# Performance work log

Measured on AMD Instinct MI355X. Metric: run time of the kernel, lower is better.

## Reference

```python
"""Hybrid decoder trunk: DEPTH layers, each one pre-RMSNorm parallel-head-group mixer sub-layer.

Inputs:  x (BATCH, SEQ, D_MODEL) f32, mem (BATCH, N_MEM, D_MODEL) f32, positions (BATCH, SEQ) int32,
         per-layer parameters stacked on a leading DEPTH axis.
Output:  (BATCH, SEQ, D_MODEL) residual stream after DEPTH layers.

Per layer: h = RMSNorm(x); one combined input projection of h whose columns are partitioned into
  [attn q | attn k | attn v | attn gate | ssm u | ssm gate | xattn q | xattn gate];
  group A: causal sliding-window GQA (window 128) with QK-norm, rotary and learned per-head sinks,
           evaluated on banded 128-blocks (each query block sees its own and the previous key block);
  group B: S5-style complex-diagonal SSM, 16-channel groups each driving a 64-dim complex state
           (ZOH discretisation, associative scan), y = Re(C h) + D u, GELU, GLU;
  group C: 4-head cross-attention into the memory tokens (QK-norm, position free);
  each group output * SiLU(its gate); concatenation over groups -> one output projection -> residual add.
"""
import math
import jax, jax.numpy as jnp
from jax import lax
import numpy as np

D_MODEL = 1024
BATCH = 8
SEQ = 4096
DEPTH = 4

EPS = 1e-6
ROPE_THETA = 10000.0
NEG_INF = -1e30
HEAD_DIM = 64
N_Q_HEADS = 8
N_KV_HEADS = 2
GQA_GROUP = N_Q_HEADS // N_KV_HEADS
WINDOW = 128
BLOCK = 128
ATTN_WIDTH = N_Q_HEADS * HEAD_DIM
KV_WIDTH = N_KV_HEADS * HEAD_DIM
SSM_CH = 16
SSM_GROUPS = 32
SSM_STATE = 64
SSM_WIDTH = SSM_GROUPS * SSM_CH
N_MEM = 256
X_HEADS = 4
X_HEAD_DIM = 128
X_WIDTH = X_HEADS * X_HEAD_DIM

MIX_WIDTH = ATTN_WIDTH + SSM_WIDTH + X_WIDTH
SPLIT_SIZES = (ATTN_WIDTH, KV_WIDTH, KV_WIDTH, ATTN_WIDTH, SSM_WIDTH, SSM_WIDTH, X_WIDTH, X_WIDTH)
IN_WIDTH = sum(SPLIT_SIZES)
SPLIT_POINTS = tuple(int(v) for v in np.cumsum(SPLIT_SIZES)[:-1])


def _rms(x, g):
    xf = x.astype(jnp.float32)
    y = xf * lax.rsqrt(jnp.mean(xf * xf, axis=-1, keepdims=True) + EPS)
    return (y * g.astype(jnp.float32)).astype(x.dtype)


def _rope(x, pos):
    half = x.shape[-1] // 2
    inv = ROPE_THETA ** (-jnp.arange(half, dtype=jnp.float32) / half)
    ang = pos.astype(jnp.float32)[..., None] * inv
    cos = jnp.cos(ang)[:, :, None, :]
    sin = jnp.sin(ang)[:, :, None, :]
    xf = x.astype(jnp.float32)
    x1, x2 = xf[..., :half], xf[..., half:]
    out = jnp.concatenate([x1 * cos - x2 * sin, x2 * cos + x1 * sin], axis=-1)
    return out.astype(x.dtype)


def _sliding_window_attn(q, k, v, sinks):
    b, s = q.shape[0], q.shape[1]
    nb = s // BLOCK
    qb = q.reshape(b, nb, BLOCK, N_KV_HEADS, GQA_GROUP, HEAD_DIM)
    kb = k.reshape(b, nb, BLOCK, N_KV_HEADS, HEAD_DIM)
    vb = v.reshape(b, nb, BLOCK, N_KV_HEADS, HEAD_DIM)
    zk = jnp.zeros_like(kb[:, :1])
    kk = jnp.concatenate([jnp.concatenate([zk, kb[:, :-1]], axis=1), kb], axis=2)
    vv = jnp.concatenate([jnp.concatenate([zk, vb[:, :-1]], axis=1), vb], axis=2)
    scale = 1.0 / math.sqrt(HEAD_DIM)
    sc = jnp.einsum('bnqhgd,bnkhd->bnhgqk', qb, kk).astype(jnp.float32) * scale
    i = jnp.arange(BLOCK)[:, None]
    j = jnp.arange(2 * BLOCK)[None, :]
    band = (j >= i + BLOCK - WINDOW + 1) & (j <= i + BLOCK)
    first = (jnp.arange(nb) > 0)[:, None, None] | (j >= BLOCK)[None]
    valid = band[None] & first
    sc = jnp.where(valid[None, :, None, None], sc, NEG_INF)
    sink = sinks.astype(jnp.float32).reshape(N_KV_HEADS, GQA_GROUP)[None, None, :, :, None, None]
    m = jnp.maximum(jnp.max(sc, axis=-1, keepdims=True), sink)
    p = jnp.exp(sc - m)
    p = p / (jnp.sum(p, axis=-1, keepdims=True) + jnp.exp(sink - m))
    o = jnp.einsum('bnhgqk,bnkhd->bnqhgd', p.astype(v.dtype), vv)
    return o.reshape(b, s, ATTN_WIDTH)


def _ssm_scan_combine(e1, e2):
    a1r, a1i, b1r, b1i = e1
    a2r, a2i, b2r, b2i = e2
    return (a1r * a2r - a1i * a2i,
            a1r * a2i + a1i * a2r,
            a2r * b1r - a2i * b1i + b2r,
            a2r * b1i + a2i * b1r + b2i)


def _s5(u, lam_re, lam_im, log_dt, b_re, b_im, c_re, c_im, d_skip, w_glu, b_glu):
    b, s = u.shape[0], u.shape[1]
    f32 = jnp.float32
    uf = u.astype(f32).reshape(b, s, SSM_GROUPS, SSM_CH)
    lr, li = lam_re.astype(f32), lam_im.astype(f32)
    dt = jnp.exp(log_dt.astype(f32))[:, None]
    mag = jnp.exp(lr * dt)
    ar, ai = mag * jnp.cos(li * dt), mag * jnp.sin(li * dt)
    den = lr * lr + li * li
    fr = ((ar - 1.0) * lr + ai * li) / den
    fi = (ai * lr - (ar - 1.0) * li) / den
    br, bi = b_re.astype(f32), b_im.astype(f32)
    bbr = fr[..., None] * br - fi[..., None] * bi
    bbi = fr[..., None] * bi + fi[..., None] * br
    xr = jnp.einsum('bsgc,gpc->bsgp', uf, bbr)
    xi = jnp.einsum('bsgc,gpc->bsgp', uf, bbi)
    a_r = jnp.broadcast_to(ar[None, None], (1, s, SSM_GROUPS, SSM_STATE))
    a_i = jnp.broadcast_to(ai[None, None], (1, s, SSM_GROUPS, SSM_STATE))
    _, _, hr, hi = lax.associative_scan(_ssm_scan_combine, (a_r, a_i, xr, xi), axis=1)
    y = (jnp.einsum('bsgp,gcp->bsgc', hr, c_re.astype(f32))
         - jnp.einsum('bsgp,gcp->bsgc', hi, c_im.astype(f32)))
    y = (y + d_skip.astype(f32).reshape(SSM_GROUPS, SSM_CH) * uf).reshape(b, s, SSM_WIDTH)
    y = jax.nn.gelu(y)
    y = y * jax.nn.sigmoid(y @ w_glu.astype(f32) + b_glu.astype(f32))
    return y.astype(u.dtype)


def _mem_cross_attn(q, k, v):
    b, s = q.shape[0], q.shape[1]
    sc = jnp.einsum('bshd,bmhd->bhsm', q, k).astype(jnp.float32) / math.sqrt(X_HEAD_DIM)
    p = jax.nn.softmax(sc, axis=-1)
    o = jnp.einsum('bhsm,bmhd->bshd', p.astype(v.dtype), v)
    return o.reshape(b, s, X_WIDTH)


def setup_inputs(seed: int = 0) -> dict:
    key = jax.random.key(seed)
    ks = jax.random.split(key, 24)
    f32 = jnp.float32
    nrm = lambda k, shape, std: jax.random.normal(k, shape, f32) * std
    x = nrm(ks[0], (BATCH, SEQ, D_MODEL), 1.0)
    mem = nrm(ks[1], (BATCH, N_MEM, D_MODEL), 1.0)
    offset = jax.random.randint(ks[2], (BATCH, 1), 0, 4096, dtype=jnp.int32)
    positions = offset + jnp.arange(SEQ, dtype=jnp.int32)[None, :]
    norm_g = 1.0 + nrm(ks[3], (DEPTH, D_MODEL), 0.02)
    w_in = nrm(ks[4], (DEPTH, D_MODEL, IN_WIDTH), D_MODEL ** -0.5)
    q_norm_g = 1.0 + nrm(ks[5], (DEPTH, HEAD_DIM), 0.02)
    k_norm_g = 1.0 + nrm(ks[6], (DEPTH, HEAD_DIM), 0.02)
    sinks = nrm(ks[7], (DEPTH, N_Q_HEADS), 0.5)
    lam_re = -0.5 + nrm(ks[8], (DEPTH, SSM_GROUPS, SSM_STATE), 0.01)
    lam_im = (math.pi * jnp.arange(SSM_STATE, dtype=f32))[None, None, :] + nrm(ks[9], (DEPTH, SSM_GROUPS, SSM_STATE), 0.01)
    log_dt = jax.random.uniform(ks[10], (DEPTH, SSM_GROUPS), f32, math.log(1e-3), math.log(1e-1))
    b_re = nrm(ks[11], (DEPTH, SSM_GROUPS, SSM_STATE, SSM_CH), (2.0 * SSM_CH) ** -0.5)
    b_im = nrm(ks[12], (DEPTH, SSM_GROUPS, SSM_STATE, SSM_CH), (2.0 * SSM_CH) ** -0.5)
    c_re = nrm(ks[13], (DEPTH, SSM_GROUPS, SSM_CH, SSM_STATE), (2.0 * SSM_STATE) ** -0.5)
    c_im = nrm(ks[14], (DEPTH, SSM_GROUPS, SSM_CH, SSM_STATE), (2.0 * SSM_STATE) ** -0.5)
    d_skip = nrm(ks[15], (DEPTH, SSM_WIDTH), 1.0)
    w_glu = nrm(ks[16], (DEPTH, SSM_WIDTH, SSM_WIDTH), SSM_WIDTH ** -0.5)
    b_glu = nrm(ks[17], (DEPTH, SSM_WIDTH), 0.02)
    mem_norm_g = 1.0 + nrm(ks[18], (DEPTH, D_MODEL), 0.02)
    w_mem_kv = nrm(ks[19], (DEPTH, D_MODEL, 2 * X_WIDTH), D_MODEL ** -0.5)
    xq_norm_g = 1.0 + nrm(ks[20], (DEPTH, X_HEAD_DIM), 0.02)
    xk_norm_g = 1.0 + nrm(ks[21], (DEPTH, X_HEAD_DIM), 0.02)
    w_out = nrm(ks[22], (DEPTH, MIX_WIDTH, D_MODEL), (MIX_WIDTH * 2.0 * DEPTH) ** -0.5)
    return {"x": x, "mem": mem, "positions": positions, "norm_g": norm_g, "w_in": w_in,
            "q_norm_g": q_norm_g, "k_norm_g": k_norm_g, "sinks": sinks,
            "lam_re": lam_re, "lam_im": lam_im, "log_dt": log_dt,
            "b_re": b_re, "b_im": b_im, "c_re": c_re, "c_im": c_im, "d_skip": d_skip,
            "w_glu": w_glu, "b_glu": b_glu, "mem_norm_g": mem_norm_g, "w_mem_kv": w_mem_kv,
            "xq_norm_g": xq_norm_g, "xk_norm_g": xk_norm_g, "w_out": w_out}


def reference(x, mem, positions, norm_g, w_in, q_norm_g, k_norm_g, sinks, lam_re, lam_im, log_dt,
              b_re, b_im, c_re, c_im, d_skip, w_glu, b_glu, mem_norm_g, w_mem_kv,
              xq_norm_g, xk_norm_g, w_out):
    b, s = x.shape[0], x.shape[1]
    for l in range(DEPTH):
        h = _rms(x, norm_g[l])
        z = h @ w_in[l]
        aq, ak, av, ag, su, sg, xq, xg = jnp.split(z, SPLIT_POINTS, axis=-1)
        aq = _rope(_rms(aq.reshape(b, s, N_Q_HEADS, HEAD_DIM), q_norm_g[l]), positions)
        ak = _rope(_rms(ak.reshape(b, s, N_KV_HEADS, HEAD_DIM), k_norm_g[l]), positions)
        av = av.reshape(b, s, N_KV_HEADS, HEAD_DIM)
        out_a = _sliding_window_attn(aq, ak, av, sinks[l]) * jax.nn.silu(ag)
        out_b = _s5(su, lam_re[l], lam_im[l], log_dt[l], b_re[l], b_im[l], c_re[l], c_im[l],
                    d_skip[l], w_glu[l], b_glu[l]) * jax.nn.silu(sg)
        mkv = _rms(mem, mem_norm_g[l]) @ w_mem_kv[l]
        mk, mv = jnp.split(mkv, 2, axis=-1)
        mk = _rms(mk.reshape(b, N_MEM, X_HEADS, X_HEAD_DIM), xk_norm_g[l])
        mv = mv.reshape(b, N_MEM, X_HEADS, X_HEAD_DIM)
        xq = _rms(xq.reshape(b, s, X_HEADS, X_HEAD_DIM), xq_norm_g[l])
        out_c = _mem_cross_attn(xq, mk, mv) * jax.nn.silu(xg)
        y = jnp.concatenate([out_a, out_b, out_c], axis=-1) @ w_out[l]
        x = x + y.astype(x.dtype)
    return x
```

## Files before the change

kernel.hip:

```cpp
#include <hip/hip_runtime.h>
#include <cstdio>
#include <stdint.h>
#include <math.h>

constexpr int D_MODEL = 1024, BATCH = 8, SEQ = 4096, DEPTH = 4, MTOK = BATCH * SEQ;
constexpr int HD = 64, NQH = 8, NKVH = 2, WINDOW = 128;
constexpr int SSM_CH = 16, SSM_G = 32, SSM_P = 64, SSM_W = 512, N_MEM = 256, XH = 4, XHD = 128;
constexpr int MIX_W = 1536, IN_W = 3328;
constexpr int ZQ = 0, ZK = 512, ZV = 640, ZG = 768, ZU = 1280, ZSG = 1792, ZXQ = 2304, ZXG = 2816;
constexpr float EPS = 1e-6f;

typedef unsigned short bf16_t;
__device__ __forceinline__ bf16_t f2bf(float f) { _Float16 h = (_Float16)f; return __builtin_bit_cast(unsigned short, h); }
__device__ __forceinline__ float bf2f(bf16_t h) { return (float)__builtin_bit_cast(_Float16, h); }
__device__ __forceinline__ float sigmoidf_(float x) { return __builtin_amdgcn_rcpf(1.f + __expf(-x)); }
__device__ __forceinline__ float siluf_(float x) { return x * sigmoidf_(x); }
__device__ __forceinline__ float gelu_tanh(float x) { const float c = 0.7978845608028654f; float u = c * (x + 0.044715f * x * x * x); return 0.5f * x * (1.f + tanhf(u)); }
__device__ __forceinline__ float wave_sum(float v) {
#pragma unroll
    for (int o = 1; o < 64; o <<= 1) v += __shfl_xor(v, o);
    return v;
}

constexpr size_t MiB = 1u << 20;
// ... 49 lines not shown
        (void)t.StaticOrder::next(full, u);
        u.c0 += 128 * (c & 1); u.half = 1; return true;
    }
};
struct SkipOrder : StaticOrder {
    int skip;
    __host__ __device__ void init2(int M, int N, int G_, int c_, int skip_) { init(M, N - BM, G_, c_); skip = skip_; }
    __host__ __device__ bool next(int i, Unit& u) const { if (!StaticOrder::next(i, u)) return false; if (u.pn >= skip) { u.pn += 1; u.c0 = u.pn * BM; } return true; }
};
struct DeferOrder {
    int nM, pn, G, c;
    __host__ __device__ void init(int M, int G_, int c_, int pn_) { nM = M / BM; G = G_; c = c_; pn = pn_; }
    __host__ __device__ bool next(int i, Unit& u) const { const int L = i * G + c; if (L >= nM) return false; u.pm = L; u.pn = pn; u.c0 = pn * BM; u.half = 0; return true; }
    __device__ __forceinline__ void a_ready(const Unit&) const {}
    __device__ __forceinline__ void done(const Unit&) const {}
};
struct MemTailOrder {
    int k, stride, nM, nwg;
    __host__ __device__ void init(int M, int N, int G, int c, int first) { nM = M / BM; nwg = nM * (N / BM); k = c - first; stride = G - first; }
    __host__ __device__ bool next(int i, Unit& u) const {
        if (k < 0) return false;
        const int L = i * stride + k; if (L >= nwg) return false;
        u.pm = L % nM; u.pn = L / nM; u.c0 = u.pn * BM; u.half = 0; return true;
    }
    __device__ __forceinline__ void a_ready(const Unit&) const {}
    __device__ __forceinline__ void done(const Unit&) const {}
};
__device__ __forceinline__ unsigned pk_f16(float lo, float hi) { f16x2 v = {(_Float16)lo, (_Float16)hi}; return __builtin_bit_cast(unsigned, v); }
__device__ __forceinline__ float h_lo(unsigned w) { return (float)__builtin_bit_cast(_Float16, (unsigned short)(w & 0xffffu)); }
__device__ __forceinline__ float h_hi(unsigned w) { return (float)__builtin_bit_cast(_Float16, (unsigned short)(w >> 16)); }

struct EpiZ {
    static constexpr bool PERM = true, AFTER_DRAIN = false;
    bf16_t* Z; const float* sumsq;
    __device__ __forceinline__ void operator()(const f32x4 (&acc)[2][2][4][2], const Unit& u, int wr, int wc, int fr, int fq) const {
        const int row0 = u.pm * BM + wr * 64 + fr, col0 = u.c0 + wc * 64 + 8 * fq; const bool full_w = !u.half;
#pragma unroll
        for (int ai = 0; ai < 2; ++ai)
#pragma unroll
            for (int m = 0; m < 4; ++m) { const int r = row0 + ai * HALF + m * 16;
                const f32x4* sp = (const f32x4*)(sumsq + (size_t)r * 16); const f32x4 s0 = sp[0], s1 = sp[1], s2 = sp[2], s3 = sp[3];
                const float ss = ((s0[0] + s0[1]) + (s0[2] + s0[3])) + ((s1[0] + s1[1]) + (s1[2] + s1[3])) + ((s2[0] + s2[1]) + (s2[2] + s2[3])) + ((s3[0] + s3[1]) + (s3[2] + s3[3]));
                const float rs = rsqrtf(ss * (1.f / D_MODEL) + EPS);
                bf16_t* rowp = Z + (size_t)r * IN_W + col0;
#pragma unroll
                for (int bj = 0; bj < 2; ++bj) { if (bj == 0 || full_w) { const f32x4 v0 = acc[ai][bj][m][0] * rs, v1 = acc[ai][bj][m][1] * rs;
                    u32x4 w; w.x = pk_f16(v0[0], v0[1]); w.y = pk_f16(v0[2], v0[3]); w.z = pk_f16(v1[0], v1[1]); w.w = pk_f16(v1[2], v1[3]);
                    *(u32x4*)(rowp + bj * 32) = w; } } }
    }
};
struct EpiGlu {
    static constexpr bool PERM = true, AFTER_DRAIN = false;
    const bf16_t* Y2; const bf16_t* Z; const float* bg; bf16_t* MIX;
    __device__ __forceinline__ void operator()(const f32x4 (&acc)[2][2][4][2], const Unit& u, int wr, int wc, int fr, int fq) const {
        const int row0 = u.pm * BM + wr * 64 + fr, col0 = u.c0 + wc * 64 + 8 * fq;
#pragma unroll
        for (int bj = 0; bj < 2; ++bj) { const int c = col0 + bj * 32;
            const f32x4 b0 = *(const f32x4*)(bg + c), b1 = *(const f32x4*)(bg + c + 4);
#pragma unroll
            for (int ai = 0; ai < 2; ++ai)
#pragma unroll
                for (int m = 0; m < 4; ++m) { const int r = row0 + ai * HALF + m * 16;
                    const u32x4 yv = *(const u32x4*)(Y2 + (size_t)r * SSM_W + c), sv = *(const u32x4*)(Z + (size_t)r * IN_W + ZSG + c);
                    const f32x4 a0 = acc[ai][bj][m][0] + b0, a1 = acc[ai][bj][m][1] + b1;
                    float o[8];
#pragma unroll
                    for (int j = 0; j < 4; ++j) { const unsigned yw = yv[j], sw = sv[j];
                        const float g0 = (j < 2) ? a0[2 * j] : a1[2 * j - 4], g1 = (j < 2) ? a0[2 * j + 1] : a1[2 * j - 3];
                        o[2 * j] = h_lo(yw) * sigmoidf_(g0) * siluf_(h_lo(sw)); o[2 * j + 1] = h_hi(yw) * sigmoidf_(g1) * siluf_(h_hi(sw)); }
                    u32x4 w; w.x = pk_f16(o[0], o[1]); w.y = pk_f16(o[2], o[3]); w.z = pk_f16(o[4], o[5]); w.w = pk_f16(o[6], o[7]);
                    *(u32x4*)(MIX + (size_t)r * MIX_W + 512 + c) = w; } }
    }
};
template <int MODE> struct EpiOut {
    static constexpr bool PERM = true, AFTER_DRAIN = false;
    const float* xin; float* xout; bf16_t* XB; float* sumsq;
    __device__ __forceinline__ void operator()(const f32x4 (&acc)[2][2][4][2], const Unit& u, int wr, int wc, int fr, int fq) const {
        const int row0 = u.pm * BM + wr * 64 + fr, col0 = u.c0 + wc * 64 + 8 * fq;
#pragma unroll
        for (int ai = 0; ai < 2; ++ai)
#pragma unroll
            for (int m = 0; m < 4; ++m) { const int r = row0 + ai * HALF + m * 16; const size_t off = (size_t)r * D_MODEL + col0; float ss = 0.f;
#pragma unroll
                for (int bj = 0; bj < 2; ++bj) { f32x4 x0, x1;
                    if (MODE == 0) { x0 = *(const f32x4*)(xin + off + bj * 32); x1 = *(const f32x4*)(xin + off + bj * 32 + 4); }
                    else { const u32x4 xv = *(const u32x4*)(XB + off + bj * 32); x0 = (f32x4){h_lo(xv.x), h_hi(xv.x), h_lo(xv.y), h_hi(xv.y)}; x1 = (f32x4){h_lo(xv.z), h_hi(xv.z), h_lo(xv.w), h_hi(xv.w)}; }
                    const f32x4 o0 = x0 + acc[ai][bj][m][0], o1 = x1 + acc[ai][bj][m][1];
                    if (MODE == 2) { *(f32x4*)(xout + off + bj * 32) = o0; *(f32x4*)(xout + off + bj * 32 + 4) = o1; }
                    else { u32x4 w; w.x = pk_f16(o0[0], o0[1]); w.y = pk_f16(o0[2], o0[3]); w.z = pk_f16(o1[0], o1[1]); w.w = pk_f16(o1[2], o1[3]); *(u32x4*)(XB + off + bj * 32) = w;
                        ss += ((o0[0] * o0[0] + o0[1] * o0[1]) + (o0[2] * o0[2] + o0[3] * o0[3])) + ((o1[0] * o1[0] + o1[1] * o1[1]) + (o1[2] * o1[2] + o1[3] * o1[3])); } }
                if (MODE != 2) { ss += __shfl_xor(ss, 16); ss += __shfl_xor(ss, 32);
                    if (fq == 0) sumsq[(size_t)r * 16 + (u.c0 >> 8) * 4 + wc] = ss; } }
    }
};
struct EpiMemF32 {
    static constexpr bool PERM = false, AFTER_DRAIN = false;
    float* C; int ldc; const float* rstd;
    __device__ __forceinline__ void operator()(const f32x4 (&acc)[2][2][4][2], const Unit& u, int wr, int wc, int fr, int fq) const {
        const int row0 = u.pm * BM + wr * 64 + fr, col0 = u.c0 + wc * 32 + 4 * fq;
#pragma unroll
        for (int ai = 0; ai < 2; ++ai)
#pragma unroll
// ... 157 lines not shown
      for (int idx = vcu * NTHREADS + tid; idx < MTOK * 32; idx += G * NTHREADS) { const int tok = idx >> 5, i = idx & 31;
          const float inv = powf(10000.0f, -(float)i / 32.0f); const float ang = (float)P.pos[tok] * inv; const double a = (double)ang;
          tab[tok * 64 + i] = f2bf((float)cos(a)); tab[tok * 64 + 32 + i] = f2bf((float)sin(a)); } }
}


typedef _Float16 f16x8 __attribute__((ext_vector_type(8)));
typedef float f32x16 __attribute__((ext_vector_type(16)));
__device__ __forceinline__ int crow(int r, int hi) { return (r & 3) + 8 * (r >> 2) + 4 * hi; }
__device__ __forceinline__ float hf(_Float16 h) { return (float)h; }
constexpr float LOG2E = 1.4426950408889634f;
__device__ __forceinline__ f16x8 pack8(const f32x16& p, int s) { f16x8 r;
#pragma unroll
    for (int j = 0; j < 8; ++j) r[j] = (_Float16)p[8 * s + j];
    return r; }


__device__ __forceinline__ void stage_tile(LAS unsigned char* st, int pitchB, int colOff, const f32x16& o, int c, int hi) {
#pragma unroll
    for (int r = 0; r < 16; ++r) *(LAS _Float16*)(st + crow(r, hi) * pitchB + (colOff + c) * 2) = (_Float16)o[r];
}
__device__ __forceinline__ float silu_fast(float x) { return x * __builtin_amdgcn_rcpf(1.f + __expf(-x)); }
constexpr int ATT_KF = 0, ATT_VF = 32768, ATT_ST = 65536;
__device__ __forceinline__ int opaque_tid() { int t = threadIdx.x; asm volatile("" : "+v"(t)); return t; }
__device__ __forceinline__ void attn_a_item(const Params& P, int layer, LAS unsigned char* lds, int item) {
    const int tid = opaque_tid(), lane = tid & 63, wave = __builtin_amdgcn_readfirstlane(tid >> 6);
    const int kvh = item & 1, blk = (item >> 1) & 31, b = item >> 6;
    const bf16_t* Z = (const bf16_t*)(P.ws + WS_Z); bf16_t* MIX = (bf16_t*)(P.ws + WS_MIX); const bf16_t* rope = (const bf16_t*)(P.ws + WS_ROPE);
    const float* kg = P.k_norm_g + layer * HD; const float* qg = P.q_norm_g + layer * HD;
    {
        const int key = tid >> 1, hh = tid & 1, tpos = blk * 128 - 128 + key; const bool valid = tpos >= 0;
        const int tok = b * SEQ + (valid ? tpos : 0);
        const bf16_t* zr = Z + (size_t)tok * IN_W;
        f16x8 x1[2], x2[2]; float ss = 0.f;
#pragma unroll
        for (int i = 0; i < 2; ++i) { const int c = 2 * hh + i; x1[i] = *(const f16x8*)(zr + ZK + kvh * HD + 8 * c); x2[i] = *(const f16x8*)(zr + ZK + kvh * HD + 32 + 8 * c);
#pragma unroll
            for (int j = 0; j < 8; ++j) { const float a = hf(x1[i][j]), c2 = hf(x2[i][j]); ss += a * a + c2 * c2; } }
        ss += __shfl_xor(ss, 1);
        const float rs = rsqrtf(ss * (1.f / HD) + EPS);
        const int kt = key >> 5, kl = key & 31;
#pragma unroll
        for (int i = 0; i < 2; ++i) { const int c = 2 * hh + i; f16x8 o1, o2;
#pragma unroll
            for (int j = 0; j < 8; ++j) { const int d = 8 * c + j; const float cs = bf2f(rope[(size_t)tok * 64 + d]), sn = bf2f(rope[(size_t)tok * 64 + 32 + d]);
                const float a = hf(x1[i][j]) * rs * kg[d], bb = hf(x2[i][j]) * rs * kg[32 + d];
                o1[j] = valid ? (_Float16)(a * cs - bb * sn) : (_Float16)0.f; o2[j] = valid ? (_Float16)(bb * cs + a * sn) : (_Float16)0.f; }
            { const int cc = c;     *(LAS f16x8*)(lds + ATT_KF + (((kt * 4 + (cc >> 1)) * 64) + kl + 32 * (cc & 1)) * 16) = o1; }
            { const int cc = c + 4; *(LAS f16x8*)(lds + ATT_KF + (((kt * 4 + (cc >> 1)) * 64) + kl + 32 * (cc & 1)) * 16) = o2; } }
        const int sK = kl >> 4, h2 = ((kl & 15) >> 2) & 1, jj = 4 * ((kl & 15) >> 3) + (kl & 3);
        LAS unsigned short* vb = (LAS unsigned short*)(lds + ATT_VF + ((((kt * 2 + hh) * 2 + sK) * 64) + 32 * h2) * 16 + 2 * jj);
#pragma unroll
        for (int i = 0; i < 4; ++i) { const v4u v = *(const v4u*)(zr + ZV + kvh * HD + 32 * hh + 8 * i);
#pragma unroll
            for (int j = 0; j < 8; ++j) { const unsigned wv = v[j >> 1]; vb[(8 * i + j) * 8] = valid ? (unsigned short)((j & 1) ? (wv >> 16) : (wv & 0xffffu)) : (unsigned short)0; } }
    }
    const int ql = lane & 31, hi = lane >> 5;
    f16x8 qfu[2][4];
#pragma unroll
    for (int ui = 0; ui < 2; ++ui) {
        const int head = 2 * (wave >> 2) + ui, w = wave & 3, hq = kvh * 4 + head;
        const int tq = b * SEQ + blk * 128 + 32 * w + ql;
        const bf16_t* zq = Z + (size_t)tq * IN_W + ZQ + hq * HD;
        f16x8 xq[4]; float ss = 0.f;
#pragma unroll
        for (int d0 = 0; d0 < 4; ++d0) { xq[d0] = *(const f16x8*)(zq + 16 * d0 + 8 * hi);
#pragma unroll
            for (int j = 0; j < 8; ++j) { const float a = hf(xq[d0][j]); ss += a * a; } }
        ss += __shfl_xor(ss, 32);
        const float rs = rsqrtf(ss * (1.f / HD) + EPS) * (0.125f * LOG2E);
#pragma unroll
        for (int d0 = 0; d0 < 2; ++d0)
#pragma unroll
            for (int j = 0; j < 8; ++j) { const int d = 16 * d0 + 8 * hi + j; const float cs = bf2f(rope[(size_t)tq * 64 + d]), sn = bf2f(rope[(size_t)tq * 64 + 32 + d]);
                const float a = hf(xq[d0][j]) * qg[d], bb = hf(xq[d0 + 2][j]) * qg[32 + d];
                qfu[ui][d0][j] = (_Float16)((a * cs - bb * sn) * rs); qfu[ui][d0 + 2][j] = (_Float16)((bb * cs + a * sn) * rs); }
    }
    __syncthreads();
#pragma unroll
    for (int ui = 0; ui < 2; ++ui) {
        const int head = 2 * (wave >> 2) + ui, w = wave & 3, hq = kvh * 4 + head;
        const f16x8* qf = qfu[ui];
        const int erow = lane >> 1, ehs = lane & 1; const size_t etok = (size_t)b * SEQ + blk * 128 + 32 * w + erow; const int ecol = hq * HD + 32 * ehs;
        v4u gv[4];
#pragma unroll
        for (int i = 0; i < 4; ++i) gv[i] = *(const v4u*)(Z + etok * IN_W + ZG + ecol + 8 * i);
        f32x16 p[5];
#pragma unroll
        for (int t = 0; t < 5; ++t) { const int kt = w + t; f32x16 acc = {};
#pragma unroll
            for (int d0 = 0; d0 < 4; ++d0) { const f16x8 kf = *(const LAS f16x8*)(lds + ATT_KF + ((kt * 4 + d0) * 64 + lane) * 16);
                acc = __builtin_amdgcn_mfma_f32_32x32x16_f16(kf, qf[d0], acc, 0, 0, 0); }
            p[t] = acc; }
        float mx = -INFINITY;
        int qlv = ql; asm volatile("" : "+v"(qlv));
#pragma unroll
        for (int t = 0; t < 5; ++t) { const bool tile_off = (blk == 0) && (w + t < 4);
#pragma unroll
            for (int r = 0; r < 16; ++r) { bool ok = !tile_off; if (t == 0) ok = ok && (crow(r, hi) > qlv); if (t == 4) ok = ok && (crow(r, hi) <= qlv);
                const float v = ok ? p[t][r] : -INFINITY; p[t][r] = v; mx = fmaxf(mx, v); } }
        mx = fmaxf(mx, __shfl_xor(mx, 32));
        const float sink2 = P.sinks[layer * NQH + hq] * LOG2E;
        mx = fmaxf(mx, sink2);
        float l = 0.f;
#pragma unroll
        for (int t = 0; t < 5; ++t)
#pragma unroll
            for (int r = 0; r < 16; ++r) { const float e = __builtin_amdgcn_exp2f(p[t][r] - mx); p[t][r] = e; l += e; }
        l += __shfl_xor(l, 32);
        l += __builtin_amdgcn_exp2f(sink2 - mx);
        const float linv = __builtin_amdgcn_rcpf(l);
        f32x16 o[2] = {};
#pragma unroll
        for (int t = 0; t < 5; ++t) { const int kt = w + t;
#pragma unroll
            for (int s2 = 0; s2 < 2; ++s2) { const f16x8 pa = pack8(p[t], s2);
#pragma unroll
                for (int db = 0; db < 2; ++db) { const f16x8 vf = *(const LAS f16x8*)(lds + ATT_VF + (((kt * 2 + db) * 2 + s2) * 64 + lane) * 16);
                    o[db] = __builtin_amdgcn_mfma_f32_32x32x16_f16(pa, vf, o[db], 0, 0, 0); } } }
        { LAS unsigned char* st = lds + ATT_ST + wave * 4608;
          stage_tile(st, 144, 0, o[0], ql, hi); stage_tile(st, 144, 32, o[1], ql, hi);
          const float li = __shfl(linv, erow);
#pragma unroll
          for (int i = 0; i < 4; ++i) { const v4u ov = *(const LAS v4u*)(st + erow * 144 + ehs * 64 + 16 * i); v4u w4;
#pragma unroll
              for (int j = 0; j < 4; ++j) w4[j] = pg8::pk_f16(pg8::h_lo(ov[j]) * li * silu_fast(pg8::h_lo(gv[i][j])), pg8::h_hi(ov[j]) * li * silu_fast(pg8::h_hi(gv[i][j])));
              *(v4u*)(MIX + etok * MIX_W + ecol + 8 * i) = w4; } }
    }
    __syncthreads();
}
__device__ __forceinline__ void phase_attn_a(const Params& P, int layer, LAS unsigned char* lds, int vcu, int G, int bx, bool defer) {
    if (defer) {
        if (bx < 128) attn_a_item(P, layer, lds, bx);
        else for (int j = 0; j < 3; ++j) attn_a_item(P, layer, lds, 128 + 3 * (bx - 128) + j);
        return; }
    for (int it = vcu; it < BATCH * 32 * NKVH; it += G) attn_a_item(P, layer, lds, it);
}

__device__ __forceinline__ void attn_c_item(const Params& P, int layer, LAS unsigned char* lds, int item) {
    const int tid = opaque_tid(), lane = tid & 63, wave = __builtin_amdgcn_readfirstlane(tid >> 6);
    const int sblk = item & 7, h = (item >> 3) & 3, b = item >> 5;
    const bf16_t* Z = (const bf16_t*)(P.ws + WS_Z); bf16_t* MIX = (bf16_t*)(P.ws + WS_MIX);
    const f16x8* KFg = (const f16x8*)(P.ws + WS_MK) + (size_t)((layer * BATCH + b) * XH + h) * (8 * 8 * 64);
    const f16x8* VFg = (const f16x8*)(P.ws + WS_MV) + (size_t)((layer * BATCH + b) * XH + h) * (8 * 4 * 2 * 64);
    const float* xqg = P.xq_norm_g + layer * XHD;
#pragma unroll
    for (int i = 0; i < 16; ++i) { const int f = wave * 16 + i; const f16x8* src = (f < 64 ? KFg + f * 64 : VFg + (f - 64) * 64) + lane;
        __builtin_amdgcn_global_load_lds((const unsigned*)src, (LAS unsigned*)(lds + f * 1024), 16, 0, 0); }
    asm volatile("s_waitcnt vmcnt(0)" ::: "memory");
    __syncthreads();
    const int ql = lane & 31, hi = lane >> 5;
    for (int ui = 0; ui < 2; ++ui) {
        const int qbase = b * SEQ + sblk * 512 + (wave * 2 + ui) * 32;
        const bf16_t* zq = Z + (size_t)(qbase + ql) * IN_W + ZXQ + h * XHD;
        f16x8 qf[8]; float ss = 0.f;
#pragma unroll
        for (int d0 = 0; d0 < 8; ++d0) { qf[d0] = *(const f16x8*)(zq + 16 * d0 + 8 * hi);
#pragma unroll
            for (int j = 0; j < 8; ++j) { const float a = hf(qf[d0][j]); ss += a * a; } }
// ... 19 lines not shown
                for (int r = 0; r < 16; ++r) mx = fmaxf(mx, p[t][r]);
            mx = fmaxf(mx, __shfl_xor(mx, 32));
            float l = 0.f;
#pragma unroll
            for (int t = 0; t < 4; ++t) {
#pragma unroll
                for (int r = 0; r < 16; ++r) { const float e = __builtin_amdgcn_exp2f(p[t][r] - mx); p[t][r] = e; l += e; }
                pa[hf2][t][0] = pack8(p[t], 0); pa[hf2][t][1] = pack8(p[t], 1); }
            l += __shfl_xor(l, 32);
            mh[hf2] = mx; lh[hf2] = l;
        }
        const float mm = fmaxf(mh[0], mh[1]); const float e0 = __builtin_amdgcn_exp2f(mh[0] - mm), e1 = __builtin_amdgcn_exp2f(mh[1] - mm);
        const float linv = __builtin_amdgcn_rcpf(lh[0] * e0 + lh[1] * e1); const float f0 = e0 * linv, f1 = e1 * linv;
#pragma unroll
        for (int db = 0; db < 4; ++db) { f32x16 o0 = {}, o1 = {};
#pragma unroll
            for (int t = 0; t < 4; ++t) {
#pragma unroll
                for (int s2 = 0; s2 < 2; ++s2) { o0 = __builtin_amdgcn_mfma_f32_32x32x16_f16(pa[0][t][s2], *(const LAS f16x8*)(lds + 65536 + (((t * 4 + db) * 2 + s2) * 64 + lane) * 16), o0, 0, 0, 0);
                    o1 = __builtin_amdgcn_mfma_f32_32x32x16_f16(pa[1][t][s2], *(const LAS f16x8*)(lds + 65536 + ((((4 + t) * 4 + db) * 2 + s2) * 64 + lane) * 16), o1, 0, 0, 0); }
                asm volatile("" ::: "memory"); }
            { LAS unsigned char* st = lds + 131072 + wave * 2560; const int erow = lane >> 1, ehs = lane & 1;
              const size_t tok = (size_t)qbase + erow; const int col = h * XHD + 32 * db + 16 * ehs;
              const v4u ga = *(const v4u*)(Z + tok * IN_W + ZXG + col), gb = *(const v4u*)(Z + tok * IN_W + ZXG + col + 8);
              const float g0 = __shfl(f0, erow), g1 = __shfl(f1, erow);
              stage_tile(st, 80, 0, o0, ql, hi);
              const v4u a0 = *(const LAS v4u*)(st + erow * 80 + ehs * 32), a1 = *(const LAS v4u*)(st + erow * 80 + ehs * 32 + 16);
              asm volatile("" ::: "memory");
              stage_tile(st, 80, 0, o1, ql, hi);
              const v4u b0 = *(const LAS v4u*)(st + erow * 80 + ehs * 32), b1 = *(const LAS v4u*)(st + erow * 80 + ehs * 32 + 16);
              v4u w0, w1;
#pragma unroll
              for (int j = 0; j < 4; ++j) {
                  w0[j] = pg8::pk_f16((pg8::h_lo(a0[j]) * g0 + pg8::h_lo(b0[j]) * g1) * silu_fast(pg8::h_lo(ga[j])), (pg8::h_hi(a0[j]) * g0 + pg8::h_hi(b0[j]) * g1) * silu_fast(pg8::h_hi(ga[j])));
                  w1[j] = pg8::pk_f16((pg8::h_lo(a1[j]) * g0 + pg8::h_lo(b1[j]) * g1) * silu_fast(pg8::h_lo(gb[j])), (pg8::h_hi(a1[j]) * g0 + pg8::h_hi(b1[j]) * g1) * silu_fast(pg8::h_hi(gb[j]))); }
              *(v4u*)(MIX + tok * MIX_W + 1024 + col) = w0; *(v4u*)(MIX + tok * MIX_W + 1024 + col + 8) = w1; }
            asm volatile("" ::: "memory"); }
    }
    __syncthreads();
}
__device__ __forceinline__ void phase_attn_c(const Params& P, int layer, LAS unsigned char* lds, int vcu, int G) {
    for (int it = vcu; it < BATCH * XH * 8; it += G) attn_c_item(P, layer, lds, it);
}
__device__ __forceinline__ void phase_memfin(const Params& P, int vcu, int G) {
    const int tid = opaque_tid(), lane = tid & 63, wave = __builtin_amdgcn_readfirstlane(tid >> 6);
    const float* mkv = (const float*)(P.ws + WS_Y2);
    for (int it = vcu * NWAVES + wave; it < DEPTH * BATCH * N_MEM; it += G * NWAVES) {
        const int l = it / (BATCH * N_MEM), row = it % (BATCH * N_MEM), b = row / N_MEM, key = row % N_MEM;
        const float* r = mkv + (size_t)row * (DEPTH * 1024) + l * 1024; const float* xkg = P.xk_norm_g + l * XHD;
        const int kt = key >> 5, kl = key & 31, sK = kl >> 4, h2 = ((kl & 15) >> 2) & 1, jj = 4 * ((kl & 15) >> 3) + (kl & 3);
        for (int h = 0; h < XH; ++h) {
            bf16_t* KF = (bf16_t*)(P.ws + WS_MK) + (size_t)((l * BATCH + b) * XH + h) * (8 * 8 * 64 * 8);
            bf16_t* VF = (bf16_t*)(P.ws + WS_MV) + (size_t)((l * BATCH + b) * XH + h) * (8 * 4 * 2 * 64 * 8);
            float v[2]; v[0] = r[h * XHD + lane]; v[1] = r[h * XHD + 64 + lane];
            const float s = wave_sum(v[0] * v[0] + v[1] * v[1]); const float rs = rsqrtf(s * (1.f / XHD) + EPS);
#pragma unroll
            for (int e = 0; e < 2; ++e) { const int d = lane + 64 * e;
                KF[(size_t)((kt * 8 + (d >> 4)) * 64 + kl + 32 * ((d >> 3) & 1)) * 8 + (d & 7)] = f2bf(v[e] * rs * xkg[d]);
                VF[(size_t)(((kt * 4 + (d >> 5)) * 2 + sK) * 64 + (d & 31) + 32 * h2) * 8 + jj] = f2bf(r[512 + h * XHD + d]); }
        }
    }
}


constexpr size_t SSMC_WE = 0, SSMC_WC = 64 * 1024, SSMC_KJ = 128 * 1024, SSMC_STRIDE = 144 * 1024;
constexpr size_t WS_A16 = WS_MISC + 128 * 1024;
__device__ __forceinline__ void ssm_consts_item(const Params& P, LAS unsigned char* lds, int item) {
    const int tid = opaque_tid(); const int l = item / SSM_G, g = item % SSM_G;
// ... 169 lines not shown
    if (threadIdx.x == 0) {
        unsigned* bar = b.bar;
        __builtin_amdgcn_s_waitcnt(0);
        unsigned nloc = b.st[0], nx = b.st[1];
        if (nloc == 0u) { xcd_barrier_complete(bar, b.x, nloc, nx); b.st[0] = nloc; b.st[1] = nx; }
        const unsigned old = xb_add(&bar[XB_XSUB(b.x)], 1u);
        const unsigned gen = old / nloc;
        if (old + 1u == (gen + 1u) * nloc) {
            __builtin_amdgcn_fence(__ATOMIC_RELEASE, "agent");
            asm volatile("s_waitcnt vmcnt(0)" ::: "memory");
            const unsigned og = xb_add(&bar[XB_TOP], 1u);
            const unsigned tg = og / nx;
            if (og + 1u == (tg + 1u) * nx) xb_add(&bar[XB_TOPGEN], 1u);
            else XB_SPIN(xb_ld(&bar[XB_TOPGEN]) == tg, bar);
            __builtin_amdgcn_fence(__ATOMIC_ACQUIRE, "agent");
            xb_add(&bar[XB_XGEN(b.x)], 1u);
            asm volatile("s_waitcnt vmcnt(0)" ::: "memory");
        } else {
            XB_SPIN(xb_ld(&bar[XB_XGEN(b.x)]) == gen, bar);
            __builtin_amdgcn_fence(__ATOMIC_ACQUIRE, "agent");
            asm volatile("s_waitcnt vmcnt(0)" ::: "memory");
        }
    }
    __syncthreads();
}
constexpr size_t WS_CTL = WS_MISC + 512 * 1024;
constexpr int CTL_BYTES = 16384;

constexpr int DEFER_TILE = 8;
__device__ __forceinline__ bool defer_mode(int layer, int G) { return layer > 0 && G == 256; }
__device__ __forceinline__ void run_inproj(const Params& P, int layer, LAS unsigned char* lds, int G, int bx) {
    unsigned char* ws = P.ws;
    pg8::Gemm g{(const bf16_t*)(ws + WS_XB), (const bf16_t*)(ws + WS_WIN) + (size_t)layer * IN_W * D_MODEL, MTOK, IN_W, D_MODEL};
    pg8::EpiZ E{(bf16_t*)(ws + WS_Z), (const float*)(ws + WS_SUMSQ)};
    if (defer_mode(layer, G)) { pg8::SkipOrder S; S.init2(g.M, g.N, G, bx, DEFER_TILE); pg8::gemm_phase<pg8::EpiZ, pg8::SkipOrder, true>(lds, g, S, E); }
    else { pg8::StaticOrder S; S.init(g.M, g.N, G, bx); pg8::gemm_phase<pg8::EpiZ, pg8::StaticOrder, true>(lds, g, S, E); }
}
__device__ __forceinline__ void run_inproj_tail(const Params& P, int layer, LAS unsigned char* lds, int G, int bx) {
    if (!defer_mode(layer, G)) return;
    unsigned char* ws = P.ws;
    pg8::Gemm g{(const bf16_t*)(ws + WS_XB), (const bf16_t*)(ws + WS_WIN) + (size_t)layer * IN_W * D_MODEL, MTOK, IN_W, D_MODEL};
    pg8::EpiZ E{(bf16_t*)(ws + WS_Z), (const float*)(ws + WS_SUMSQ)};
    pg8::DeferOrder S; S.init(g.M, G, bx, DEFER_TILE); pg8::gemm_phase<pg8::EpiZ, pg8::DeferOrder, true>(lds, g, S, E);
}
__device__ __forceinline__ void run_glu(const Params& P, int layer, LAS unsigned char* lds, int G, int bx) {
    unsigned char* ws = P.ws;
    pg8::Gemm g{(const bf16_t*)(ws + WS_Y2), (const bf16_t*)(ws + WS_WGLU) + (size_t)layer * SSM_W * SSM_W, MTOK, SSM_W, SSM_W}; pg8::StaticOrder S; S.init(g.M, g.N, G, bx);
    pg8::EpiGlu E{(const bf16_t*)(ws + WS_Y2), (const bf16_t*)(ws + WS_Z), P.b_glu + layer * SSM_W, (bf16_t*)(ws + WS_MIX)};
    pg8::gemm_phase<pg8::EpiGlu, pg8::StaticOrder, true>(lds, g, S, E);
}
__device__ __forceinline__ void run_outproj(const Params& P, int layer, LAS unsigned char* lds, int G, int bx) {
    unsigned char* ws = P.ws;
    pg8::Gemm g{(const bf16_t*)(ws + WS_MIX), (const bf16_t*)(ws + WS_WOUT) + (size_t)layer * D_MODEL * MIX_W, MTOK, D_MODEL, MIX_W}; pg8::StaticOrder S; S.init(g.M, g.N, G, bx);
    if (layer == 0) { pg8::EpiOut<0> E{P.x, P.out, (bf16_t*)(ws + WS_XB), (float*)(ws + WS_SUMSQ)}; pg8::gemm_phase<pg8::EpiOut<0>, pg8::StaticOrder, true>(lds, g, S, E); }
    else if (layer + 1 < DEPTH) { pg8::EpiOut<1> E{P.x, P.out, (bf16_t*)(ws + WS_XB), (float*)(ws + WS_SUMSQ)}; pg8::gemm_phase<pg8::EpiOut<1>, pg8::StaticOrder, true>(lds, g, S, E); }
    else { pg8::EpiOut<2> E{P.x, P.out, (bf16_t*)(ws + WS_XB), (float*)(ws + WS_SUMSQ)}; pg8::gemm_phase<pg8::EpiOut<2>, pg8::StaticOrder, true>(lds, g, S, E); }
}
__device__ __forceinline__ void run_memgemm(const Params& P, LAS unsigned char* lds, int G, int bx) {
    unsigned char* ws = P.ws;
    pg8::Gemm g{(const bf16_t*)(ws + WS_MEMB), (const bf16_t*)(ws + WS_WMEM), BATCH * N_MEM, DEPTH * 1024, D_MODEL}; pg8::MemTailOrder S; S.init(g.M, g.N, G, bx, ((MTOK / 256) * (IN_W / 256)) % G);
    pg8::EpiMemF32 E{(float*)(ws + WS_Y2), DEPTH * 1024, (const float*)(ws + WS_MISC)};
    pg8::gemm_phase<pg8::EpiMemF32, pg8::MemTailOrder, true>(lds, g, S, E);
}


template <class T> __device__ __forceinline__ T* as_global(unsigned long long v) { return (T*)(__attribute__((address_space(1))) T*)v; }
__device__ __forceinline__ Params load_params() {
    typedef const volatile unsigned long long __attribute__((address_space(4)))* kp_t;
    kp_t kp = (kp_t)__builtin_amdgcn_kernarg_segment_ptr();
    Params q;
    q.x = as_global<const float>(kp[0]); q.mem = as_global<const float>(kp[1]); q.pos = as_global<const int>(kp[2]); q.norm_g = as_global<const float>(kp[3]);
    q.w_in = as_global<const float>(kp[4]); q.q_norm_g = as_global<const float>(kp[5]); q.k_norm_g = as_global<const float>(kp[6]); q.sinks = as_global<const float>(kp[7]);
    q.lam_re = as_global<const float>(kp[8]); q.lam_im = as_global<const float>(kp[9]); q.log_dt = as_global<const float>(kp[10]); q.b_re = as_global<const float>(kp[11]);
    q.b_im = as_global<const float>(kp[12]); q.c_re = as_global<const float>(kp[13]); q.c_im = as_global<const float>(kp[14]); q.d_skip = as_global<const float>(kp[15]);
    q.w_glu = as_global<const float>(kp[16]); q.b_glu = as_global<const float>(kp[17]); q.mem_norm_g = as_global<const float>(kp[18]); q.w_mem_kv = as_global<const float>(kp[19]);
// ... 57 lines not shown
```

Measured before the change: 2.139 ms.

## Fuse QK-norm, rotary and SiLU gates into input-projection GEMM epilogue

The in-projection epilogue now applies per-head RMSNorm with gains, rotary embedding and the softmax scale to the q and k columns, and SiLU to all gate columns, before writing Z. The attention, cross-attention and GLU consumers drop that work and read the pre-processed values directly. Each normalization and rotation runs once per token instead of being repeated by every attention item that loads the same key rows. The cost is a heavier, branchy epilogue with cross-lane shuffles and extra rope loads. The half-width store guard (full_w) was also removed, so both 32-column halves are now always written.

Result: no change. 2.117 ms (-1.0%).

```diff
diff --git a/kernel.hip b/kernel.hip
--- a/kernel.hip
+++ b/kernel.hip
@@ -105,9 +105,13 @@
 
 struct EpiZ {
     static constexpr bool PERM = true, AFTER_DRAIN = false;
-    bf16_t* Z; const float* sumsq;
+    bf16_t* Z; const float* sumsq; const bf16_t* rope; const float* qg; const float* kg;
     __device__ __forceinline__ void operator()(const f32x4 (&acc)[2][2][4][2], const Unit& u, int wr, int wc, int fr, int fq) const {
-        const int row0 = u.pm * BM + wr * 64 + fr, col0 = u.c0 + wc * 64 + 8 * fq; const bool full_w = !u.half;
+        const int row0 = u.pm * BM + wr * 64 + fr, cw = u.c0 + wc * 64, col0 = cw + 8 * fq;
+        const bool is_q = cw < ZK, is_k = (cw >= ZK) && (cw < ZV), is_gate = (cw >= ZG && cw < ZU) || (cw >= ZSG && cw < ZXQ) || (cw >= ZXG);
+        f32x4 g0a = {1.f, 1.f, 1.f, 1.f}, g0b = g0a, g1a = g0a, g1b = g0a; float qs = 1.f;
+        if (is_q || is_k) { const float* g = is_q ? qg : kg; g0a = *(const f32x4*)(g + 8 * fq); g0b = *(const f32x4*)(g + 8 * fq + 4); g1a = *(const f32x4*)(g + 32 + 8 * fq); g1b = *(const f32x4*)(g + 36 + 8 * fq);
+            if (is_q) qs = 0.125f * 1.4426950408889634f; }
 #pragma unroll
         for (int ai = 0; ai < 2; ++ai)
 #pragma unroll
@@ -115,11 +119,25 @@
                 const f32x4* sp = (const f32x4*)(sumsq + (size_t)r * 16); const f32x4 s0 = sp[0], s1 = sp[1], s2 = sp[2], s3 = sp[3];
                 const float ss = ((s0[0] + s0[1]) + (s0[2] + s0[3])) + ((s1[0] + s1[1]) + (s1[2] + s1[3])) + ((s2[0] + s2[1]) + (s2[2] + s2[3])) + ((s3[0] + s3[1]) + (s3[2] + s3[3]));
                 const float rs = rsqrtf(ss * (1.f / D_MODEL) + EPS);
+                f32x4 a0 = acc[ai][0][m][0] * rs, a1 = acc[ai][0][m][1] * rs, b0 = acc[ai][1][m][0] * rs, b1 = acc[ai][1][m][1] * rs;
+                if (is_q || is_k) {
+                    float hs = ((a0[0] * a0[0] + a0[1] * a0[1]) + (a0[2] * a0[2] + a0[3] * a0[3])) + ((a1[0] * a1[0] + a1[1] * a1[1]) + (a1[2] * a1[2] + a1[3] * a1[3]))
+                             + ((b0[0] * b0[0] + b0[1] * b0[1]) + (b0[2] * b0[2] + b0[3] * b0[3])) + ((b1[0] * b1[0] + b1[1] * b1[1]) + (b1[2] * b1[2] + b1[3] * b1[3]));
+                    hs += __shfl_xor(hs, 16); hs += __shfl_xor(hs, 32);
+                    const float rn = rsqrtf(hs * (1.f / HD) + EPS);
+                    const u32x4 cv = *(const u32x4*)(rope + (size_t)r * 64 + 8 * fq), sv = *(const u32x4*)(rope + (size_t)r * 64 + 32 + 8 * fq);
+                    a0 = a0 * g0a * rn; a1 = a1 * g0b * rn; b0 = b0 * g1a * rn; b1 = b1 * g1b * rn;
+                    const f32x4 c0 = {h_lo(cv.x), h_hi(cv.x), h_lo(cv.y), h_hi(cv.y)}, c1 = {h_lo(cv.z), h_hi(cv.z), h_lo(cv.w), h_hi(cv.w)};
+                    const f32x4 n0 = {h_lo(sv.x), h_hi(sv.x), h_lo(sv.y), h_hi(sv.y)}, n1 = {h_lo(sv.z), h_hi(sv.z), h_lo(sv.w), h_hi(sv.w)};
+                    const f32x4 ra0 = (a0 * c0 - b0 * n0) * qs, ra1 = (a1 * c1 - b1 * n1) * qs, rb0 = (b0 * c0 + a0 * n0) * qs, rb1 = (b1 * c1 + a1 * n1) * qs;
+                    a0 = ra0; a1 = ra1; b0 = rb0; b1 = rb1;
+                } else if (is_gate) {
+#pragma unroll
+                    for (int j = 0; j < 4; ++j) { a0[j] = a0[j] * sigmoidf_(a0[j]); a1[j] = a1[j] * sigmoidf_(a1[j]); b0[j] = b0[j] * sigmoidf_(b0[j]); b1[j] = b1[j] * sigmoidf_(b1[j]); }
+                }
                 bf16_t* rowp = Z + (size_t)r * IN_W + col0;
-#pragma unroll
-                for (int bj = 0; bj < 2; ++bj) { if (bj == 0 || full_w) { const f32x4 v0 = acc[ai][bj][m][0] * rs, v1 = acc[ai][bj][m][1] * rs;
-                    u32x4 w; w.x = pk_f16(v0[0], v0[1]); w.y = pk_f16(v0[2], v0[3]); w.z = pk_f16(v1[0], v1[1]); w.w = pk_f16(v1[2], v1[3]);
-                    *(u32x4*)(rowp + bj * 32) = w; } } }
+                u32x4 w; w.x = pk_f16(a0[0], a0[1]); w.y = pk_f16(a0[2], a0[3]); w.z = pk_f16(a1[0], a1[1]); w.w = pk_f16(a1[2], a1[3]); *(u32x4*)(rowp) = w;
+                w.x = pk_f16(b0[0], b0[1]); w.y = pk_f16(b0[2], b0[3]); w.z = pk_f16(b1[0], b1[1]); w.w = pk_f16(b1[2], b1[3]); *(u32x4*)(rowp + 32) = w; }
     }
 };
 struct EpiGlu {
@@ -140,7 +158,7 @@
 #pragma unroll
                     for (int j = 0; j < 4; ++j) { const unsigned yw = yv[j], sw = sv[j];
                         const float g0 = (j < 2) ? a0[2 * j] : a1[2 * j - 4], g1 = (j < 2) ? a0[2 * j + 1] : a1[2 * j - 3];
-                        o[2 * j] = h_lo(yw) * sigmoidf_(g0) * siluf_(h_lo(sw)); o[2 * j + 1] = h_hi(yw) * sigmoidf_(g1) * siluf_(h_hi(sw)); }
+                        o[2 * j] = h_lo(yw) * sigmoidf_(g0) * h_lo(sw); o[2 * j + 1] = h_hi(yw) * sigmoidf_(g1) * h_hi(sw); }
                     u32x4 w; w.x = pk_f16(o[0], o[1]); w.y = pk_f16(o[2], o[3]); w.z = pk_f16(o[4], o[5]); w.w = pk_f16(o[6], o[7]);
                     *(u32x4*)(MIX + (size_t)r * MIX_W + 512 + c) = w; } }
     }
@@ -364,20 +382,11 @@
         const int key = tid >> 1, hh = tid & 1, tpos = blk * 128 - 128 + key; const bool valid = tpos >= 0;
         const int tok = b * SEQ + (valid ? tpos : 0);
         const bf16_t* zr = Z + (size_t)tok * IN_W;
-        f16x8 x1[2], x2[2]; float ss = 0.f;
-#pragma unroll
-        for (int i = 0; i < 2; ++i) { const int c = 2 * hh + i; x1[i] = *(const f16x8*)(zr + ZK + kvh * HD + 8 * c); x2[i] = *(const f16x8*)(zr + ZK + kvh * HD + 32 + 8 * c);
-#pragma unroll
-            for (int j = 0; j < 8; ++j) { const float a = hf(x1[i][j]), c2 = hf(x2[i][j]); ss += a * a + c2 * c2; } }
-        ss += __shfl_xor(ss, 1);
-        const float rs = rsqrtf(ss * (1.f / HD) + EPS);
         const int kt = key >> 5, kl = key & 31;
 #pragma unroll
-        for (int i = 0; i < 2; ++i) { const int c = 2 * hh + i; f16x8 o1, o2;
-#pragma unroll
-            for (int j = 0; j < 8; ++j) { const int d = 8 * c + j; const float cs = bf2f(rope[(size_t)tok * 64 + d]), sn = bf2f(rope[(size_t)tok * 64 + 32 + d]);
-                const float a = hf(x1[i][j]) * rs * kg[d], bb = hf(x2[i][j]) * rs * kg[32 + d];
-                o1[j] = valid ? (_Float16)(a * cs - bb * sn) : (_Float16)0.f; o2[j] = valid ? (_Float16)(bb * cs + a * sn) : (_Float16)0.f; }
+        for (int i = 0; i < 2; ++i) { const int c = 2 * hh + i;
+            f16x8 o1 = *(const f16x8*)(zr + ZK + kvh * HD + 8 * c), o2 = *(const f16x8*)(zr + ZK + kvh * HD + 32 + 8 * c);
+            if (!valid) { o1 = (f16x8){0, 0, 0, 0, 0, 0, 0, 0}; o2 = o1; }
             { const int cc = c;     *(LAS f16x8*)(lds + ATT_KF + (((kt * 4 + (cc >> 1)) * 64) + kl + 32 * (cc & 1)) * 16) = o1; }
             { const int cc = c + 4; *(LAS f16x8*)(lds + ATT_KF + (((kt * 4 + (cc >> 1)) * 64) + kl + 32 * (cc & 1)) * 16) = o2; } }
         const int sK = kl >> 4, h2 = ((kl & 15) >> 2) & 1, jj = 4 * ((kl & 15) >> 3) + (kl & 3);
@@ -394,19 +403,8 @@
         const int head = 2 * (wave >> 2) + ui, w = wave & 3, hq = kvh * 4 + head;
         const int tq = b * SEQ + blk * 128 + 32 * w + ql;
         const bf16_t* zq = Z + (size_t)tq * IN_W + ZQ + hq * HD;
-        f16x8 xq[4]; float ss = 0.f;
-#pragma unroll
-        for (int d0 = 0; d0 < 4; ++d0) { xq[d0] = *(const f16x8*)(zq + 16 * d0 + 8 * hi);
-#pragma unroll
-            for (int j = 0; j < 8; ++j) { const float a = hf(xq[d0][j]); ss += a * a; } }
-        ss += __shfl_xor(ss, 32);
-        const float rs = rsqrtf(ss * (1.f / HD) + EPS) * (0.125f * LOG2E);
-#pragma unroll
-        for (int d0 = 0; d0 < 2; ++d0)
-#pragma unroll
-            for (int j = 0; j < 8; ++j) { const int d = 16 * d0 + 8 * hi + j; const float cs = bf2f(rope[(size_t)tq * 64 + d]), sn = bf2f(rope[(size_t)tq * 64 + 32 + d]);
-                const float a = hf(xq[d0][j]) * qg[d], bb = hf(xq[d0 + 2][j]) * qg[32 + d];
-                qfu[ui][d0][j] = (_Float16)((a * cs - bb * sn) * rs); qfu[ui][d0 + 2][j] = (_Float16)((bb * cs + a * sn) * rs); }
+#pragma unroll
+        for (int d0 = 0; d0 < 4; ++d0) qfu[ui][d0] = *(const f16x8*)(zq + 16 * d0 + 8 * hi);
     }
     __syncthreads();
 #pragma unroll
@@ -456,7 +454,7 @@
 #pragma unroll
           for (int i = 0; i < 4; ++i) { const v4u ov = *(const LAS v4u*)(st + erow * 144 + ehs * 64 + 16 * i); v4u w4;
 #pragma unroll
-              for (int j = 0; j < 4; ++j) w4[j] = pg8::pk_f16(pg8::h_lo(ov[j]) * li * silu_fast(pg8::h_lo(gv[i][j])), pg8::h_hi(ov[j]) * li * silu_fast(pg8::h_hi(gv[i][j])));
+              for (int j = 0; j < 4; ++j) w4[j] = pg8::pk_f16(pg8::h_lo(ov[j]) * li * pg8::h_lo(gv[i][j]), pg8::h_hi(ov[j]) * li * pg8::h_hi(gv[i][j]));
               *(v4u*)(MIX + etok * MIX_W + ecol + 8 * i) = w4; } }
     }
     __syncthreads();
@@ -542,8 +540,8 @@
               v4u w0, w1;
 #pragma unroll
               for (int j = 0; j < 4; ++j) {
-                  w0[j] = pg8::pk_f16((pg8::h_lo(a0[j]) * g0 + pg8::h_lo(b0[j]) * g1) * silu_fast(pg8::h_lo(ga[j])), (pg8::h_hi(a0[j]) * g0 + pg8::h_hi(b0[j]) * g1) * silu_fast(pg8::h_hi(ga[j])));
-                  w1[j] = pg8::pk_f16((pg8::h_lo(a1[j]) * g0 + pg8::h_lo(b1[j]) * g1) * silu_fast(pg8::h_lo(gb[j])), (pg8::h_hi(a1[j]) * g0 + pg8::h_hi(b1[j]) * g1) * silu_fast(pg8::h_hi(gb[j]))); }
+                  w0[j] = pg8::pk_f16((pg8::h_lo(a0[j]) * g0 + pg8::h_lo(b0[j]) * g1) * pg8::h_lo(ga[j]), (pg8::h_hi(a0[j]) * g0 + pg8::h_hi(b0[j]) * g1) * pg8::h_hi(ga[j]));
+                  w1[j] = pg8::pk_f16((pg8::h_lo(a1[j]) * g0 + pg8::h_lo(b1[j]) * g1) * pg8::h_lo(gb[j]), (pg8::h_hi(a1[j]) * g0 + pg8::h_hi(b1[j]) * g1) * pg8::h_hi(gb[j])); }
               *(v4u*)(MIX + tok * MIX_W + 1024 + col) = w0; *(v4u*)(MIX + tok * MIX_W + 1024 + col + 8) = w1; }
             asm volatile("" ::: "memory"); }
     }
@@ -779,7 +777,7 @@
 __device__ __forceinline__ void run_inproj(const Params& P, int layer, LAS unsigned char* lds, int G, int bx) {
     unsigned char* ws = P.ws;
     pg8::Gemm g{(const bf16_t*)(ws + WS_XB), (const bf16_t*)(ws + WS_WIN) + (size_t)layer * IN_W * D_MODEL, MTOK, IN_W, D_MODEL};
-    pg8::EpiZ E{(bf16_t*)(ws + WS_Z), (const float*)(ws + WS_SUMSQ)};
+    pg8::EpiZ E{(bf16_t*)(ws + WS_Z), (const float*)(ws + WS_SUMSQ), (const bf16_t*)(ws + WS_ROPE), P.q_norm_g + layer * HD, P.k_norm_g + layer * HD};
     if (defer_mode(layer, G)) { pg8::SkipOrder S; S.init2(g.M, g.N, G, bx, DEFER_TILE); pg8::gemm_phase<pg8::EpiZ, pg8::SkipOrder, true>(lds, g, S, E); }
     else { pg8::StaticOrder S; S.init(g.M, g.N, G, bx); pg8::gemm_phase<pg8::EpiZ, pg8::StaticOrder, true>(lds, g, S, E); }
 }
@@ -787,7 +785,7 @@
     if (!defer_mode(layer, G)) return;
     unsigned char* ws = P.ws;
     pg8::Gemm g{(const bf16_t*)(ws + WS_XB), (const bf16_t*)(ws + WS_WIN) + (size_t)layer * IN_W * D_MODEL, MTOK, IN_W, D_MODEL};
-    pg8::EpiZ E{(bf16_t*)(ws + WS_Z), (const float*)(ws + WS_SUMSQ)};
+    pg8::EpiZ E{(bf16_t*)(ws + WS_Z), (const float*)(ws + WS_SUMSQ), (const bf16_t*)(ws + WS_ROPE), P.q_norm_g + layer * HD, P.k_norm_g + layer * HD};
     pg8::DeferOrder S; S.init(g.M, G, bx, DEFER_TILE); pg8::gemm_phase<pg8::EpiZ, pg8::DeferOrder, true>(lds, g, S, E);
 }
 __device__ __forceinline__ void run_glu(const Params& P, int layer, LAS unsigned char* lds, int G, int bx) {
```
